# Kernel optimization log

Hardware: AMD Instinct MI355X
Metric: run time of the kernel (lower is better)

## Reference

```python
import jax, jax.numpy as jnp
from jax import lax
import numpy as np

D_MODEL = 1024
BATCH = 8
SEQ = 4096
DEPTH = 2
DEC_BATCH = 4
DEC_SEQ = 8192

HEAD_DIM = 64
N_ATTN_HEADS = 8
ATTN_WIDTH = N_ATTN_HEADS * HEAD_DIM
DILATED_PATTERNS = ((128, 1), (512, 4), (2048, 16))
ROT_DIM = HEAD_DIM // 4
ROPE_THETA = 500000.0
N_DN_HEADS = 4
DN_HEAD_DIM = 128
DN_WIDTH = N_DN_HEADS * DN_HEAD_DIM
CHUNK = 64
CONV_K = 5
D_FF = 2816
IN_WIDTH = 3 * ATTN_WIDTH + 4 * DN_WIDTH + 4 * N_DN_HEADS
MIX_WIDTH = ATTN_WIDTH + DN_WIDTH
N_MOD = 9
EPS = 1e-6


def _rmsnorm(x, w):
    xf = x.astype(jnp.float32)
    y = xf * lax.rsqrt(jnp.mean(xf * xf, axis=-1, keepdims=True) + EPS)
    return (y * w.astype(jnp.float32)).astype(x.dtype)


def _l2norm(x):
    return x * lax.rsqrt(jnp.sum(x * x, axis=-1, keepdims=True) + EPS)


def _partial_rope(x):
    S = x.shape[1]
    half = ROT_DIM // 2
    inv = ROPE_THETA ** (-jnp.arange(half, dtype=jnp.float32) / half)
    ang = jnp.arange(S, dtype=jnp.float32)[:, None] * inv[None, :]
    cos = jnp.cos(ang)[None, :, None, :]
    sin = jnp.sin(ang)[None, :, None, :]
    xr = x[..., :ROT_DIM].astype(jnp.float32)
    x1, x2 = xr[..., :half], xr[..., half:]
    rot = jnp.concatenate([x1 * cos - x2 * sin, x2 * cos + x1 * sin], axis=-1).astype(x.dtype)
    return jnp.concatenate([rot, x[..., ROT_DIM:]], axis=-1)


def _dilated_window_attn(q, k, v, dilation, radius):
    B, S, H, Dh = q.shape
    L = S // dilation
    G = B * dilation

    def to_sub(t):
        return t.reshape(B, L, dilation, H, Dh).transpose(0, 2, 1, 3, 4).reshape(G, L, H, Dh)

    qs, ks, vs = to_sub(q), to_sub(k), to_sub(v)
    nb = -(-L // radius)
    Lp = nb * radius
    qb = jnp.pad(qs, ((0, 0), (0, Lp - L), (0, 0), (0, 0))).reshape(G, nb, radius, H, Dh)

    def kblocks(t):
        tp = jnp.pad(t, ((0, 0), (radius, Lp - L + radius), (0, 0), (0, 0))).reshape(G, nb + 2, radius, H, Dh)
        return jnp.concatenate([tp[:, :-2], tp[:, 1:-1], tp[:, 2:]], axis=2)

    kb, vb = kblocks(ks), kblocks(vs)
    qpos = np.arange(nb)[:, None] * radius + np.arange(radius)[None, :]
    kpos = np.arange(nb)[:, None] * radius - radius + np.arange(3 * radius)[None, :]
    valid = ((kpos[:, None, :] >= 0) & (kpos[:, None, :] < L)
             & (np.abs(qpos[:, :, None] - kpos[:, None, :]) <= radius))

    scores = jnp.einsum('gnqhd,gnkhd->gnhqk', qb, kb).astype(jnp.float32) * (Dh ** -0.5)
    scores = jnp.where(valid[None, :, None], scores, -1e30)
    m = jnp.max(scores, axis=-1, keepdims=True)
    p = jnp.exp(scores - m)
    denom = jnp.sum(p, axis=-1, keepdims=True)
    o = jnp.einsum('gnhqk,gnkhd->gnhqd', p, vb.astype(jnp.float32)) / denom
    lse = (m + jnp.log(denom))[..., 0]

    o = o.transpose(0, 1, 3, 2, 4).reshape(G, Lp, H, Dh)[:, :L]
    o = o.reshape(B, dilation, L, H, Dh).transpose(0, 2, 1, 3, 4).reshape(B, S, H, Dh)
    lse = lse.transpose(0, 1, 3, 2).reshape(G, Lp, H)[:, :L]
    lse = lse.reshape(B, dilation, L, H).transpose(0, 2, 1, 3).reshape(B, S, H)
    return o, lse


def _short_conv(x, w):
    S = x.shape[1]
    pad = CONV_K // 2
    xp = jnp.pad(x, ((0, 0), (pad, pad), (0, 0)))
    y = xp[:, 0:S] * w[0]
    for j in range(1, CONV_K):
        y = y + xp[:, j:j + S] * w[j]
    return jax.nn.silu(y)


def _gated_delta_chunked(q, k, v, g, beta):
    B, S, H, Dk = q.shape
    Dv = v.shape[-1]
    N = S // CHUNK

    def chunks(t):
        return t.reshape(B, N, CHUNK, H, t.shape[-1]).transpose(1, 0, 3, 2, 4)

    qc, kc, vc = chunks(q), chunks(k), chunks(v)
    gc = jnp.cumsum(g.reshape(B, N, CHUNK, H).transpose(1, 0, 3, 2), axis=-1)
    bc = beta.reshape(B, N, CHUNK, H).transpose(1, 0, 3, 2)
    lower = np.tril(np.ones((CHUNK, CHUNK), dtype=bool))
    strict = np.tril(np.ones((CHUNK, CHUNK), dtype=bool), -1)
    decay = jnp.exp(jnp.where(lower, gc[..., :, None] - gc[..., None, :], -jnp.inf))
    kbeta = kc * bc[..., None]
    A = jnp.where(strict, jnp.einsum('nbhid,nbhjd->nbhij', kbeta, kc) * decay, 0.0)
    eye = jnp.eye(CHUNK, dtype=jnp.float32)
    T = lax.linalg.triangular_solve(eye + A, jnp.broadcast_to(eye, A.shape), left_side=True, lower=True)
    u = T @ (vc * bc[..., None])
    w = T @ (kbeta * jnp.exp(gc)[..., None])
    qk = jnp.einsum('nbhid,nbhjd->nbhij', qc, kc) * decay

    def step(state, xs):
        q_i, k_i, u_i, w_i, qk_i, g_i = xs
        v_new = u_i - w_i @ state
        o = (q_i * jnp.exp(g_i)[..., None]) @ state + qk_i @ v_new
        g_last = g_i[..., -1]
        k_dec = k_i * jnp.exp(g_last[..., None] - g_i)[..., None]
        state = state * jnp.exp(g_last)[..., None, None] + jnp.einsum('bhcd,bhce->bhde', k_dec, v_new)
        return state, o

    state0 = jnp.zeros((B, H, Dk, Dv), jnp.float32)
    _, o = lax.scan(step, state0, (qc, kc, u, w, qk, gc))
    return o.transpose(1, 0, 3, 2, 4).reshape(B, S, H, Dv)


def _mixer(h, w_in, conv_w, a_log, dt_bias, dn_norm, w_out):
    B, S, _ = h.shape
    proj = h @ w_in
    aq, ak, av, dn_qkv, z, a, b = jnp.split(
        proj, [ATTN_WIDTH, 2 * ATTN_WIDTH, 3 * ATTN_WIDTH, 3 * ATTN_WIDTH + 3 * DN_WIDTH,
               3 * ATTN_WIDTH + 4 * DN_WIDTH, 3 * ATTN_WIDTH + 4 * DN_WIDTH + 2 * N_DN_HEADS], axis=-1)

    aq = _partial_rope(aq.reshape(B, S, N_ATTN_HEADS, HEAD_DIM))
    ak = _partial_rope(ak.reshape(B, S, N_ATTN_HEADS, HEAD_DIM))
    av = av.reshape(B, S, N_ATTN_HEADS, HEAD_DIM)
    outs, lses = [], []
    for window, dil in DILATED_PATTERNS:
        o_g, lse_g = _dilated_window_attn(aq, ak, av, dil, window // (2 * dil))
        outs.append(o_g)
        lses.append(lse_g)
    wts = jax.nn.softmax(jnp.stack(lses, axis=0), axis=0)
    attn = jnp.sum(wts[..., None] * jnp.stack(outs, axis=0), axis=0)
    attn = attn.reshape(B, S, ATTN_WIDTH).astype(h.dtype)

    qkv = _short_conv(dn_qkv, conv_w).astype(jnp.float32)
    dq, dk, dv = jnp.split(qkv, 3, axis=-1)
    dq = _l2norm(dq.reshape(B, S, N_DN_HEADS, DN_HEAD_DIM)) * (DN_HEAD_DIM ** -0.5)
    dk = _l2norm(dk.reshape(B, S, N_DN_HEADS, DN_HEAD_DIM))
    dv = dv.reshape(B, S, N_DN_HEADS, DN_HEAD_DIM)
    a = a.astype(jnp.float32).reshape(B, S, 2, N_DN_HEADS)
    g = -jnp.exp(a_log.astype(jnp.float32)) * jax.nn.softplus(a + dt_bias.astype(jnp.float32))
    beta = jax.nn.sigmoid(b.astype(jnp.float32).reshape(B, S, 2, N_DN_HEADS))
    o_f = _gated_delta_chunked(dq, dk, dv, g[:, :, 0], beta[:, :, 0])
    flip = lambda t: jnp.flip(t, axis=1)
    o_b = flip(_gated_delta_chunked(flip(dq), flip(dk), flip(dv), flip(g[:, :, 1]), flip(beta[:, :, 1])))
    o = o_f + o_b
    zf = z.astype(jnp.float32).reshape(B, S, N_DN_HEADS, DN_HEAD_DIM)
    o = o * lax.rsqrt(jnp.mean(o * o, axis=-1, keepdims=True) + EPS) * dn_norm.astype(jnp.float32) * jax.nn.silu(zf)
    dn = o.reshape(B, S, DN_WIDTH).astype(h.dtype)

    return jnp.concatenate([attn, dn], axis=-1) @ w_out


def _swiglu(h, w_gate, w_up, w_down):
    return (jax.nn.silu(h @ w_gate) * (h @ w_up)) @ w_down


def _trunk(x, c, ada_w, ada_b, norm_ffn1, ffn1_w_gate, ffn1_w_up, ffn1_w_down, norm_mix, w_in, conv_w,
           a_log, dt_bias, dn_norm, w_out, norm_ffn2, ffn2_w_gate, ffn2_w_up, ffn2_w_down, norm_final):
    sc = jax.nn.silu(c)
    for l in range(DEPTH):
        mod = (sc @ ada_w[l] + ada_b[l])[:, None, :]
        sh1, sc1, gt1, sh2, sc2, gt2, sh3, sc3, gt3 = jnp.split(mod, N_MOD, axis=-1)
        h = _rmsnorm(x, norm_ffn1[l]) * (1 + sc1) + sh1
        x = x + 0.5 * gt1 * _swiglu(h, ffn1_w_gate[l], ffn1_w_up[l], ffn1_w_down[l])
        h = _rmsnorm(x, norm_mix[l]) * (1 + sc2) + sh2
        x = x + gt2 * _mixer(h, w_in[l], conv_w[l], a_log[l], dt_bias[l], dn_norm[l], w_out[l])
        h = _rmsnorm(x, norm_ffn2[l]) * (1 + sc3) + sh3
        x = x + 0.5 * gt3 * _swiglu(h, ffn2_w_gate[l], ffn2_w_up[l], ffn2_w_down[l])
    return _rmsnorm(x, norm_final)


def setup_inputs(seed: int = 0) -> dict:
    key = jax.random.key(seed)
    ks = jax.random.split(key, 24)
    f32 = jnp.float32
    D, F = D_MODEL, D_FF
    nrm = lambda k, shape, scale: jax.random.normal(k, shape, f32) * scale
    gain = lambda k, shape: 1.0 + 0.02 * jax.random.normal(k, shape, f32)
    dt = jnp.exp(jax.random.uniform(ks[13], (DEPTH, 2, N_DN_HEADS), f32, np.log(1e-3), np.log(1e-1)))
    return {
        "x_prompt": nrm(ks[0], (BATCH, SEQ, D), 1.0),
        "x_sample": nrm(ks[1], (DEC_BATCH, DEC_SEQ, D), 1.0),
        "c_prompt": nrm(ks[2], (BATCH, D), 1.0),
        "c_sample": nrm(ks[3], (DEC_BATCH, D), 1.0),
        "ada_w": nrm(ks[4], (DEPTH, D, N_MOD * D), D ** -0.5),
        "ada_b": nrm(ks[5], (DEPTH, N_MOD * D), 0.02),
        "norm_ffn1": gain(ks[6], (DEPTH, D)),
        "ffn1_w_gate": nrm(ks[7], (DEPTH, D, F), D ** -0.5),
        "ffn1_w_up": nrm(ks[8], (DEPTH, D, F), D ** -0.5),
        "ffn1_w_down": nrm(ks[9], (DEPTH, F, D), F ** -0.5),
        "norm_mix": gain(ks[10], (DEPTH, D)),
        "w_in": nrm(ks[11], (DEPTH, D, IN_WIDTH), D ** -0.5),
        "conv_w": nrm(ks[12], (DEPTH, CONV_K, 3 * DN_WIDTH), CONV_K ** -0.5),
        "a_log": jnp.log(jax.random.uniform(ks[14], (DEPTH, 2, N_DN_HEADS), f32, 1.0, 16.0)),
        "dt_bias": dt + jnp.log(-jnp.expm1(-dt)),
        "dn_norm": gain(ks[15], (DEPTH, DN_HEAD_DIM)),
        "w_out": nrm(ks[16], (DEPTH, MIX_WIDTH, D), MIX_WIDTH ** -0.5),
        "norm_ffn2": gain(ks[17], (DEPTH, D)),
        "ffn2_w_gate": nrm(ks[18], (DEPTH, D, F), D ** -0.5),
        "ffn2_w_up": nrm(ks[19], (DEPTH, D, F), D ** -0.5),
        "ffn2_w_down": nrm(ks[20], (DEPTH, F, D), F ** -0.5),
        "norm_final": gain(ks[21], (D,)),
    }


def reference(x_prompt, x_sample, c_prompt, c_sample, ada_w, ada_b, norm_ffn1, ffn1_w_gate, ffn1_w_up,
              ffn1_w_down, norm_mix, w_in, conv_w, a_log, dt_bias, dn_norm, w_out, norm_ffn2, ffn2_w_gate,
              ffn2_w_up, ffn2_w_down, norm_final):
    y_prompt = _trunk(x_prompt, c_prompt, ada_w, ada_b, norm_ffn1, ffn1_w_gate, ffn1_w_up, ffn1_w_down,
                      norm_mix, w_in, conv_w, a_log, dt_bias, dn_norm, w_out, norm_ffn2, ffn2_w_gate,
                      ffn2_w_up, ffn2_w_down, norm_final)
    y_sample = _trunk(x_sample, c_sample, ada_w, ada_b, norm_ffn1, ffn1_w_gate, ffn1_w_up, ffn1_w_down,
                      norm_mix, w_in, conv_w, a_log, dt_bias, dn_norm, w_out, norm_ffn2, ffn2_w_gate,
                      ffn2_w_up, ffn2_w_down, norm_final)
    return (y_prompt, y_sample)
```

## Files before the change

kernel.hip:

```cpp
#include <hip/hip_runtime.h>
#include <hip/hip_cooperative_groups.h>
#include <cstdio>
#include <cstdint>
namespace cg = cooperative_groups;
namespace pg8 {
#define PG8_LAS __attribute__((address_space(3)))
typedef unsigned short bf16_t;
typedef short bf16x8 __attribute__((ext_vector_type(8)));
typedef float f32x4 __attribute__((ext_vector_type(4)));
typedef unsigned u32x4 __attribute__((ext_vector_type(4)));
constexpr int BM = 256, BK = 64, HALF = 128, HTB = HALF * BK * 2  , STAGE_BYTES = 8 * HTB, NXCD = 8, WGM = 8;

__host__ __device__ __forceinline__ int lds_byte(int r, int c) { const int st = (r >> 4) * 2 + (c >> 5), rr = r & 15, cc = c & 31, ob = rr * 64 + cc * 2; return st * 1024 + (ob ^ (((ob >> 9) & 1) << 5)); }
__host__ __device__ __forceinline__ void stage_rc(int b, int& R, int& C) { const int st = b / 1024, sb = b % 1024, swz = sb ^ (((sb >> 9) & 1) << 5); R = (st >> 1) * 16 + swz / 64; C = (st & 1) * 32 + (swz % 64) / 2; }
__host__ __device__ __forceinline__ int perm32(int rho) { const int n = rho >> 4, i = rho & 15; return 8 * (i >> 2) + 4 * n + (i & 3); }

struct Unit { int pm, pn; };
struct Gemm { const bf16_t* A; const bf16_t* Bt; int M, N, K; };

struct StaticOrder {
    int nM, nN, nwg, G, c;
    __host__ __device__ void init(int M, int N, int G_, int c_) { nM = M / BM; nN = N / BM; nwg = nM * nN; G = G_; c = c_; }
    __host__ __device__ bool next(int i, Unit& u) const {
        const long L = (long)i * G + c; if (L >= nwg) return false;
// ... 181 lines not shown
            PG8_BAR; PG8_WAIT_L(0); PG8_MMA(0, 1, At, B1); PG8_BAR;
            PG8_LDA(At, 0, 1); PG8_STAGE(PG8_SA(0, 0), a2, voffA);
            PG8_BAR; PG8_WAIT_L(0); PG8_MMA(1, 0, At, B0); PG8_BAR; PG8_SCHED;
            PG8_STAGE(PG8_SB(0, 1), b2 + hstep, voffB);
            PG8_WAIT_V(6); PG8_BAR; PG8_MMA(1, 1, At, B1); PG8_BAR;
            PG8_LDB(B0, 1, 0); PG8_SCHED; PG8_LDA(At, 1, 0); PG8_STAGE(PG8_SA(0, 1), a2 + hstep, voffA);
            PG8_WAIT_L(8); PG8_BAR; PG8_WAIT_L(0); PG8_MMA(0, 0, At, B0); PG8_BAR; PG8_SCHED;
            PG8_LDB(B1, 1, 1); PG8_STAGE(PG8_SB(1, 0), b3, voffB);
            PG8_BAR; PG8_WAIT_L(0); PG8_MMA(0, 1, At, B1); PG8_BAR;
            PG8_LDA(At, 1, 1); PG8_STAGE(PG8_SA(1, 0), a3, voffA);
            PG8_BAR; PG8_WAIT_L(0); PG8_MMA(1, 0, At, B0); PG8_BAR; PG8_SCHED;
            PG8_STAGE(PG8_SB(1, 1), b3 + hstep, voffB);
            PG8_WAIT_V(6); PG8_BAR; PG8_MMA(1, 1, At, B1); PG8_BAR;
            }
        }
        if constexpr (ALIGN_EPI) { if (wr == 0) PG8_BAR; }
        if constexpr (!Epi::AFTER_DRAIN) { E(acc, cur, wr, wc, fr, fq); S.done(cur); }
        if (!has_next) break;
#pragma unroll
        for (int a = 0; a < 2; ++a)
#pragma unroll
            for (int b = 0; b < 2; ++b)
#pragma unroll
                for (int m = 0; m < 4; ++m)
#pragma unroll
                    for (int n = 0; n < 2; ++n) acc[a][b][m][n] = (f32x4){0.f, 0.f, 0.f, 0.f};
        cur = nxt; cA = nA; cB = nB; ++ui;
        if constexpr (ALIGN_EPI) { if (wr == 1) PG8_BAR; }
    }
    PG8_WAIT_V(0);
    if constexpr (!ALIGN_EPI) { if (wr == 0) PG8_BAR; }
    PG8_BAR;
    if constexpr (Epi::AFTER_DRAIN) { E.fused(acc, cur, wr, wc, fr, fq, lds, wid, lane); S.done(cur); }
#undef PG8_SA
#undef PG8_SB
#undef PG8_STAGE
#undef PG8_LDA
#undef PG8_LDB
#undef PG8_MMA
#undef PG8_WAIT_V
#undef PG8_WAIT_L
#undef PG8_BAR
#undef PG8_SCHED
}
}

#define LAS __attribute__((address_space(3)))
typedef unsigned short bf16;
typedef short bf16x8 __attribute__((ext_vector_type(8)));
typedef short s16x4 __attribute__((ext_vector_type(4)));
typedef float f32x4 __attribute__((ext_vector_type(4)));
typedef unsigned v4u __attribute__((ext_vector_type(4)));
typedef unsigned v2u __attribute__((ext_vector_type(2)));
#define MFMA16(a, b, c) __builtin_amdgcn_mfma_f32_16x16x32_bf16((a), (b), (c), 0, 0, 0)
#define CAT8(lo, hi) __builtin_shufflevector((lo), (hi), 0, 1, 2, 3, 4, 5, 6, 7)
#define LDS_WAIT() asm volatile("s_waitcnt lgkmcnt(0)" ::: "memory")

constexpr int D = 1024, FF = 2816, MH = 32768, NPROJ = 3840, INW = 3600;
constexpr float EPS = 1e-6f;
constexpr size_t MiB = 1u << 20;
constexpr size_t WS_MOD = 1 * MiB, WS_ROPE = 2 * MiB;
constexpr size_t WS_WGU1 = 4 * MiB, WS_WD1 = 15 * MiB, WS_WIN = 15 * MiB + 5632 * 1024, WS_WOUT = 28 * MiB, WS_WGU2 = 30 * MiB, WS_WD2 = 41 * MiB;
constexpr size_t WS_H = 48 * MiB, WS_DQ = 48 * MiB, WS_DK = 80 * MiB, WS_DV = 112 * MiB, WS_OF = 80 * MiB, WS_OB = 112 * MiB;
constexpr size_t WS_ACT = 112 * MiB, WS_PA = 144 * MiB, WS_Z = 240 * MiB, WS_CH = 272 * MiB, WS_PD = 272 * MiB, WS_OG = 272 * MiB, WS_LSE = 368 * MiB, WS_MIX = 374 * MiB;
constexpr size_t WS_AB = 496 * MiB, WS_GB = 498 * MiB, WS_GC = 500 * MiB, WS_END = 501 * MiB;
constexpr int LDS_BYTES = 163840;
constexpr int CHJOB = 57344;

__device__ __forceinline__ float bf2f(unsigned short v) { return __uint_as_float(((unsigned)v) << 16); }
__device__ __forceinline__ float bflo(unsigned w) { return __uint_as_float(w << 16); }
__device__ __forceinline__ float bfhi(unsigned w) { return __uint_as_float(w & 0xffff0000u); }
__device__ __forceinline__ unsigned pk2(float lo, float hi) { return pg8::cvt_pk_bf16(lo, hi); }
__device__ __forceinline__ float opaque_one() { float o = 1.0f; asm volatile("" : "+v"(o)); return o; }
__device__ __forceinline__ float silu(float v) { return v * __builtin_amdgcn_rcpf(1.0f + __expf(-v)); }
__device__ __forceinline__ float wave_sum(float v) {
#pragma unroll
    for (int o = 1; o < 64; o <<= 1) v += __shfl_xor(v, o);
    return v;
}
__device__ __forceinline__ bf16x8 pack8(const f32x4 a, const f32x4 b) {
    v4u w; w.x = pk2(a[0], a[1]); w.y = pk2(a[2], a[3]); w.z = pk2(b[0], b[1]); w.w = pk2(b[2], b[3]);
    return __builtin_bit_cast(bf16x8, w);
}
__device__ __forceinline__ f32x4 ld_bf4(const bf16* p) { const v2u w = *(const v2u*)p; return (f32x4){bflo(w.x), bfhi(w.x), bflo(w.y), bfhi(w.y)}; }

__device__ __forceinline__ void ph_mod(const float* c_prompt, const float* c_sample, const float* ada_w, const float* ada_b, float* MOD, LAS unsigned char* lds) {
    const int tid = pg8::otid(), lane = tid & 63, wave = tid >> 6;
    LAS float* sc = (LAS float*)lds;
    LAS float* red = (LAS float*)(lds + 49152);
    for (int i = tid; i < 12 * 1024; i += 512) { const int b = i >> 10, k = i & 1023; const float v = b < 8 ? c_prompt[b * 1024 + k] : c_sample[(b - 8) * 1024 + k]; sc[i] = silu(v); }
    __syncthreads();
    const int cl = tid & 7, kg = tid >> 3;
    for (int item = blockIdx.x; item < 576; item += gridDim.x) {
        const int layer = item / 288, cg32 = item % 288, col = cg32 * 32 + cl * 4;
        float acc[12][4];
#pragma unroll
        for (int b = 0; b < 12; ++b)
#pragma unroll
            for (int j = 0; j < 4; ++j) acc[b][j] = 0.f;
        const float* wp = ada_w + (size_t)layer * 1024 * 9216 + col;
#pragma unroll 4
        for (int kk = 0; kk < 16; ++kk) { const int k = kg * 16 + kk; const f32x4 w = *(const f32x4*)(wp + (size_t)k * 9216);
#pragma unroll
            for (int b = 0; b < 12; ++b) { const float s = sc[b * 1024 + k];
#pragma unroll
                for (int j = 0; j < 4; ++j) acc[b][j] += s * w[j]; } }
#pragma unroll
        for (int b = 0; b < 12; ++b)
#pragma unroll
            for (int j = 0; j < 4; ++j) { float v = acc[b][j]; v += __shfl_xor(v, 8); v += __shfl_xor(v, 16); v += __shfl_xor(v, 32); if ((lane >> 3) == 0) red[(wave * 8 + cl) * 48 + b * 4 + j] = v; }
        __syncthreads();
        if (tid < 384) { const int b = tid >> 5, c = tid & 31; float s = 0.f;
#pragma unroll
            for (int w = 0; w < 8; ++w) s += red[(w * 8 + (c >> 2)) * 48 + b * 4 + (c & 3)];
            MOD[(size_t)(layer * 12 + b) * 9216 + cg32 * 32 + c] = s + ada_b[layer * 9216 + cg32 * 32 + c]; }
        __syncthreads();
    }
}
__device__ __forceinline__ void ph_rope(float* ROPE) {
    for (int idx = blockIdx.x * 512 + pg8::otid(); idx < 8192 * 8; idx += gridDim.x * 512) {
        const int s = idx >> 3, i = idx & 7;
        const float inv = exp2f(-(float)i * 0.125f * 18.931568569324174f);
        const float ang = (float)s * inv;
        double rev = (double)ang * 0.15915494309189535; rev -= __builtin_rint(rev);
        const float fr = (float)rev;
        ROPE[s * 16 + i] = __builtin_amdgcn_cosf(fr); ROPE[s * 16 + 8 + i] = __builtin_amdgcn_sinf(fr);
    }
}
__device__ __forceinline__ void tr_item(const float* W, int K, int N, bf16* WT, int k0, int n0, int dst_row0, LAS float* scr, int lane) {
#pragma unroll 8
    for (int i = 0; i < 32; ++i) { const int kk = 2 * i + (lane >> 5), n = n0 + (lane & 31); scr[kk * 33 + (lane & 31)] = (n < N) ? W[(size_t)(k0 + kk) * N + n] : 0.f; }
    LDS_WAIT();
    const int c = lane & 7;
#pragma unroll
    for (int j = 0; j < 4; ++j) { const int n = (lane >> 3) + 8 * j; const LAS float* s = scr + (8 * c) * 33 + n;
        v4u o; o.x = pk2(s[0 * 33], s[1 * 33]); o.y = pk2(s[2 * 33], s[3 * 33]); o.z = pk2(s[4 * 33], s[5 * 33]); o.w = pk2(s[6 * 33], s[7 * 33]);
        *(v4u*)(WT + (size_t)(dst_row0 + n) * K + k0 + 8 * c) = o; }
    LDS_WAIT();
}
__device__ __forceinline__ void ph_wconv(const float* wg1, const float* wu1, const float* wd1, const float* wg2, const float* wu2, const float* wd2, const float* win, const float* wout,
                                         int layer, unsigned char* ws, LAS unsigned char* lds) {
    const int tid_ = pg8::otid(), lane = tid_ & 63, wave = tid_ >> 6;
    LAS float* scr = (LAS float*)(lds + wave * 16384);
    const int gw = blockIdx.x * 8 + wave, NGW = gridDim.x * 8;
    constexpr int I_GU = 16 * 88, I_DN = 44 * 32, I_IN = 16 * 120, I_OUT = 16 * 32;
    constexpr int NIT = 6 * I_GU + I_IN + I_OUT;
    static_assert(I_DN == I_GU, "item counts");
    for (int it = gw; it < NIT; it += NGW) {
        int r = it;
        if (r < 6 * I_GU) {
            const int which = r / I_GU; r -= which * I_GU;
            const int f = which / 3, t = which % 3;
            if (t < 2) { const float* W = (f ? (t ? wu2 : wg2) : (t ? wu1 : wg1)) + (size_t)layer * D * FF; bf16* WT = (bf16*)(ws + (f ? WS_WGU2 : WS_WGU1));
                const int kb = r / 88, nb = r % 88, n0 = nb * 32; tr_item(W, D, FF, WT, kb * 64, n0, (n0 >> 7) * 256 + t * 128 + (n0 & 127), scr, lane); }
            else { const float* W = (f ? wd2 : wd1) + (size_t)layer * D * FF; bf16* WT = (bf16*)(ws + (f ? WS_WD2 : WS_WD1));
                const int kb = r / 32, nb = r % 32; tr_item(W, FF, D, WT, kb * 64, nb * 32, nb * 32, scr, lane); }
            continue;
        }
        r -= 6 * I_GU;
        if (r < I_IN) { const int kb = r / 120, nb = r % 120; tr_item(win + (size_t)layer * D * INW, D, INW, (bf16*)(ws + WS_WIN), kb * 64, nb * 32, nb * 32, scr, lane); continue; }
        r -= I_IN;
        { const int kb = r / 32, nb = r % 32; tr_item(wout + (size_t)layer * D * D, D, D, (bf16*)(ws + WS_WOUT), kb * 64, nb * 32, nb * 32, scr, lane); }
    }
}
__device__ __forceinline__ void ph_norm(const float* x, const float* nw, const float* modl, int sb, int half, bf16* H) {
    const int tid_ = pg8::otid(), lane = tid_ & 63, wave = tid_ >> 6;
// ... 172 lines not shown
                for (int rg = 0; rg < 4; ++rg) { const int j = 16 * jt + 4 * g + rg; o[rg] = (j < i) ? bi * c[rg] * __expf(gi - gj[rg]) : 0.f; }
                *(LAS f32x4*)(Al + i * 68 + 16 * jt + 4 * g) = o; } }
        unsigned char* chb = CH + (size_t)job * CHJOB;
        bf16* UT = (bf16*)chb; bf16* Wm = (bf16*)(chb + 16384); bf16* KT = (bf16*)(chb + 32768); bf16* QK = (bf16*)(chb + 49152);
#pragma unroll
        for (int it = 0; it < 4; ++it) { const int i = 16 * it + l15; const float gi = gcs[i];
            bf16x8 qfr[4];
#pragma unroll
            for (int ks = 0; ks < 4; ++ks) qfr[ks] = *(const bf16x8*)(DQ + (size_t)TOK(i) * 512 + h * 128 + 32 * ks + 8 * g);
#pragma unroll
            for (int jt = 0; jt < 4; ++jt) { v2u out = {0u, 0u};
                if (jt <= it) { f32x4 c = {0.f, 0.f, 0.f, 0.f};
#pragma unroll
                    for (int ks = 0; ks < 4; ++ks) c = MFMA16(kf[jt][ks], qfr[ks], c);
                    const f32x4 gj = *(const LAS f32x4*)(gcs + 16 * jt + 4 * g); f32x4 o;
#pragma unroll
                    for (int rg = 0; rg < 4; ++rg) { const int j = 16 * jt + 4 * g + rg; o[rg] = (j <= i) ? c[rg] * __expf(gi - gj[rg]) : 0.f; }
                    out.x = pk2(o[0], o[1]); out.y = pk2(o[2], o[3]); }
                *(v2u*)(QK + i * 64 + 16 * jt + 4 * g) = out; } }
        LDS_WAIT();
        float t[64];
#pragma unroll
        for (int i = 0; i < 64; ++i) { float a0 = 0.f, a1 = 0.f, a2 = 0.f, a3 = 0.f;
#pragma unroll
            for (int j4 = 0; j4 * 4 < i; ++j4) { const f32x4 a = *(const LAS f32x4*)(Al + i * 68 + 4 * j4);
                if (4 * j4 + 0 < i) a0 += a[0] * t[4 * j4 + 0];
                if (4 * j4 + 1 < i) a1 += a[1] * t[4 * j4 + 1];
                if (4 * j4 + 2 < i) a2 += a[2] * t[4 * j4 + 2];
                if (4 * j4 + 3 < i) a3 += a[3] * t[4 * j4 + 3]; }
            t[i] = ((lane == i) ? 1.f : 0.f) - ((a0 + a1) + (a2 + a3)); }
        const float bc = bts[lane], ec = bc * __expf(gcs[lane]);
        LDS_WAIT();
#pragma unroll
        for (int i = 0; i < 64; ++i) { const unsigned w = pk2(t[i] * bc, t[i] * ec); TP[i * 64 + lane] = (bf16)(w & 0xffffu); TPP[i * 64 + lane] = (bf16)(w >> 16); }
        LDS_WAIT();
        bf16x8 tf[4][2];
#pragma unroll
        for (int mt = 0; mt < 4; ++mt)
#pragma unroll
            for (int ks = 0; ks < 2; ++ks) tf[mt][ks] = *(const LAS bf16x8*)(TP + (16 * mt + l15) * 64 + 32 * ks + 8 * g);
        for (int nt = 0; nt < 8; ++nt) {
            bf16x8 vf[2];
#pragma unroll
            for (int ks = 0; ks < 2; ++ks)
#pragma unroll
                for (int e = 0; e < 8; ++e) vf[ks][e] = (short)DV[(size_t)TOK(32 * ks + 8 * g + e) * 512 + h * 128 + 16 * nt + l15];
#pragma unroll
            for (int mt = 0; mt < 4; ++mt) { f32x4 c = {0.f, 0.f, 0.f, 0.f};
#pragma unroll
                for (int ks = 0; ks < 2; ++ks) c = MFMA16(tf[mt][ks], vf[ks], c);
                c *= one;
                v2u w; w.x = pk2(c[0], c[1]); w.y = pk2(c[2], c[3]); *(v2u*)(UT + (16 * nt + l15) * 64 + 16 * mt + 4 * g) = w; }
        }
#pragma unroll
        for (int mt = 0; mt < 4; ++mt)
#pragma unroll
            for (int ks = 0; ks < 2; ++ks) tf[mt][ks] = *(const LAS bf16x8*)(TPP + (16 * mt + l15) * 64 + 32 * ks + 8 * g);
        for (int dt = 0; dt < 8; ++dt) {
            bf16x8 kt[2];
#pragma unroll
            for (int ks = 0; ks < 2; ++ks) {
#pragma unroll
                for (int e = 0; e < 8; ++e) kt[ks][e] = (short)DK[(size_t)TOK(32 * ks + 8 * g + e) * 512 + h * 128 + 16 * dt + l15];
                *(bf16x8*)(KT + (16 * dt + l15) * 64 + 32 * ks + 8 * g) = kt[ks]; }
#pragma unroll
            for (int mt = 0; mt < 4; ++mt) { f32x4 c = {0.f, 0.f, 0.f, 0.f};
#pragma unroll
                for (int ks = 0; ks < 2; ++ks) c = MFMA16(kt[ks], tf[mt][ks], c);
                c *= one;
                v2u w; w.x = pk2(c[0], c[1]); w.y = pk2(c[2], c[3]); *(v2u*)(Wm + (16 * mt + l15) * 128 + 16 * dt + 4 * g) = w; }
        }
        LDS_WAIT();
    }
}
#define TOKN(c, nn) (seqbase + (dir ? (S - 1 - (64 * (nn) + (c))) : (64 * (nn) + (c))))
constexpr int SC_PW = 288, SC_PK = 160;
constexpr int SC_W = 0, SC_Q = 64 * SC_PW, SC_QK = 2 * 64 * SC_PW, SC_KT = SC_QK + 64 * SC_PK, SC_GC = SC_KT + 128 * SC_PK, SC_BUF = SC_GC + 256;
static_assert(2 * SC_BUF + 4 * 5120 <= LDS_BYTES - 256, "scan LDS image");
__device__ __forceinline__ void ph_scan(const bf16* DQ, const unsigned char* CH, const float* GC, bf16* OF, bf16* OB, int S, int lgS, int half, LAS unsigned char* lds) {
    const int wave = __builtin_amdgcn_readfirstlane(pg8::otid() >> 6);
    const float one = opaque_one();
#define SC_BAR() do { asm volatile("s_waitcnt lgkmcnt(0)" ::: "memory"); __builtin_amdgcn_s_barrier(); asm volatile("" ::: "memory"); } while (0)
    const int nchain = half ? 32 : 64, cps = S >> 6;
    for (int chain = blockIdx.x; chain < nchain; chain += gridDim.x) {
        const int dir = chain & 1, h = (chain >> 1) & 3, seq = chain >> 3, seqbase = seq << lgS;
        __syncthreads();
        if (wave >= 4) {
            const int lt = pg8::otid() - 256;
            const int wr0 = lt >> 4, wc = lt & 15, kr0 = lt >> 3, kc = lt & 7;
            v4u rwA[4], rqA[4], rkA[2], rtA[4], rwB[4], rqB[4], rkB[2], rtB[4]; f32x4 rgA = {0.f, 0.f, 0.f, 0.f}, rgB = rgA;
#define SC_LD(rw, rq, rk, rt, rg, n_) do { const int nn_ = (n_); const int job = ((seq * cps + nn_) << 3) | (h << 1) | dir; const unsigned char* chb = CH + (size_t)job * CHJOB; \
                const bf16* Wm_ = (const bf16*)(chb + 16384); const bf16* KT_ = (const bf16*)(chb + 32768); const bf16* QK_ = (const bf16*)(chb + 49152); \
                _Pragma("unroll") for (int k = 0; k < 4; ++k) { rw[k] = *(const v4u*)(Wm_ + (wr0 + 16 * k) * 128 + wc * 8); rq[k] = *(const v4u*)(DQ + (size_t)TOKN(wr0 + 16 * k, nn_) * 512 + h * 128 + wc * 8); rt[k] = *(const v4u*)(KT_ + (kr0 + 32 * k) * 64 + kc * 8); } \
                _Pragma("unroll") for (int k = 0; k < 2; ++k) rk[k] = *(const v4u*)(QK_ + (kr0 + 32 * k) * 64 + kc * 8); \
                if (lt < 16) rg = *(const f32x4*)(GC + (size_t)job * 64 + 4 * lt); } while (0)
#define SC_ST(rw, rq, rk, rt, rg, n_) do { LAS unsigned char* b_ = lds + ((n_) & 1) * SC_BUF; \
                _Pragma("unroll") for (int k = 0; k < 4; ++k) { *(LAS v4u*)(b_ + SC_W + (wr0 + 16 * k) * SC_PW + wc * 16) = rw[k]; *(LAS v4u*)(b_ + SC_Q + (wr0 + 16 * k) * SC_PW + wc * 16) = rq[k]; *(LAS v4u*)(b_ + SC_KT + (kr0 + 32 * k) * SC_PK + kc * 16) = rt[k]; } \
                _Pragma("unroll") for (int k = 0; k < 2; ++k) *(LAS v4u*)(b_ + SC_QK + (kr0 + 32 * k) * SC_PK + kc * 16) = rk[k]; \
                if (lt < 16) *(LAS f32x4*)(b_ + SC_GC + 16 * lt) = rg; } while (0)
            SC_LD(rwA, rqA, rkA, rtA, rgA, 0);
            for (int n = 0; n < cps; n += 2) {
                SC_LD(rwB, rqB, rkB, rtB, rgB, n + 1);
                SC_ST(rwA, rqA, rkA, rtA, rgA, n);
                SC_BAR();
                if (n + 2 < cps) SC_LD(rwA, rqA, rkA, rtA, rgA, n + 2);
                SC_ST(rwB, rqB, rkB, rtB, rgB, n + 1);
                SC_BAR();
            }
#undef SC_LD
#undef SC_ST
            SC_BAR();
        } else {
            const int tidc = pg8::otid(), lane = tidc & 63, l15 = lane & 15, g = lane >> 4;
            const int dv0 = wave * 32;
            LAS unsigned char* ost = lds + 2 * SC_BUF + wave * 5120;
            bf16* OX = dir ? OB : OF;
            f32x4 St[8][2];
#pragma unroll
            for (int t = 0; t < 8; ++t) { St[t][0] = (f32x4){0.f, 0.f, 0.f, 0.f}; St[t][1] = St[t][0]; }
            v2u utA[4][2];
#define SC_UT(UT__, n_) do { const int jb_ = ((seq * cps + (n_)) << 3) | (h << 1) | dir; const bf16* UT_ = (const bf16*)(CH + (size_t)jb_ * CHJOB); \
                _Pragma("unroll") for (int mt = 0; mt < 4; ++mt) _Pragma("unroll") for (int nt = 0; nt < 2; ++nt) UT__[mt][nt] = *(const v2u*)(UT_ + (dv0 + 16 * nt + l15) * 64 + 16 * mt + 4 * g); } while (0)
            SC_UT(utA, 0);
            SC_BAR();
#define SC_FRAG(p_) CAT8(*(const LAS s16x4*)(p_), *(const LAS s16x4*)((p_) + 32))
            for (int n = 0; n < cps; ++n) {
                const LAS unsigned char* buf = lds + (n & 1) * SC_BUF;
                const LAS float* gcl = (const LAS float*)(buf + SC_GC);
                const float glast = gcl[63];
                bf16x8 sb[4][2];
#pragma unroll
                for (int ks = 0; ks < 4; ++ks)
#pragma unroll
                    for (int nt = 0; nt < 2; ++nt) sb[ks][nt] = pack8(St[2 * ks][nt] * one, St[2 * ks + 1][nt] * one);
                f32x4 vnew[4][2];
#pragma unroll
                for (int mt = 0; mt < 4; ++mt) { const LAS unsigned char* wrow = buf + SC_W + (16 * mt + l15) * SC_PW + 8 * g;
                    bf16x8 wf[4];
#pragma unroll
                    for (int ks = 0; ks < 4; ++ks) wf[ks] = SC_FRAG(wrow + 64 * ks);
                    __builtin_amdgcn_sched_barrier(0);
                    f32x4 ws0 = {0.f, 0.f, 0.f, 0.f}, ws1 = ws0;
#pragma unroll
                    for (int ks = 0; ks < 4; ++ks) { ws0 = MFMA16(wf[ks], sb[ks][0], ws0); ws1 = MFMA16(wf[ks], sb[ks][1], ws1); }
                    vnew[mt][0] = (f32x4){bflo(utA[mt][0].x), bfhi(utA[mt][0].x), bflo(utA[mt][0].y), bfhi(utA[mt][0].y)} - ws0;
                    vnew[mt][1] = (f32x4){bflo(utA[mt][1].x), bfhi(utA[mt][1].x), bflo(utA[mt][1].y), bfhi(utA[mt][1].y)} - ws1;
                    __builtin_amdgcn_sched_barrier(0);
                }
                if (n + 1 < cps) SC_UT(utA, n + 1);
                bf16x8 vb[2][2], vbs[2][2];
#pragma unroll
                for (int k2 = 0; k2 < 2; ++k2)
#pragma unroll
                    for (int nt = 0; nt < 2; ++nt) vb[k2][nt] = pack8(vnew[2 * k2][nt], vnew[2 * k2 + 1][nt]);
#pragma unroll
                for (int mt = 0; mt < 4; ++mt) { const LAS unsigned char* qrow = buf + SC_Q + (16 * mt + l15) * SC_PW + 8 * g; const LAS unsigned char* qkrow = buf + SC_QK + (16 * mt + l15) * SC_PK + 8 * g;
                    bf16x8 qf[4], kf2[2];
#pragma unroll
                    for (int ks = 0; ks < 4; ++ks) qf[ks] = SC_FRAG(qrow + 64 * ks);
#pragma unroll
                    for (int k2 = 0; k2 < 2; ++k2) kf2[k2] = SC_FRAG(qkrow + 64 * k2);
                    const f32x4 gv = *(const LAS f32x4*)(gcl + 16 * mt + 4 * g);
                    __builtin_amdgcn_sched_barrier(0);
                    f32x4 o0 = {0.f, 0.f, 0.f, 0.f}, o1 = o0;
#pragma unroll
                    for (int ks = 0; ks < 4; ++ks) { o0 = MFMA16(qf[ks], sb[ks][0], o0); o1 = MFMA16(qf[ks], sb[ks][1], o1); }
#pragma unroll
                    for (int rg = 0; rg < 4; ++rg) { const float e = __expf(gv[rg]); o0[rg] *= e; o1[rg] *= e; }
#pragma unroll
                    for (int k2 = 0; k2 < 2; ++k2) { o0 = MFMA16(kf2[k2], vb[k2][0], o0); o1 = MFMA16(kf2[k2], vb[k2][1], o1); }
#pragma unroll
                    for (int rg = 0; rg < 4; ++rg) { LAS bf16* osp = (LAS bf16*)(ost + (16 * mt + 4 * g + rg) * 80) + l15;
                        osp[0] = (bf16)(pk2(o0[rg] * one, 0.f) & 0xffffu); osp[16] = (bf16)(pk2(o1[rg] * one, 0.f) & 0xffffu); }
                    __builtin_amdgcn_sched_barrier(0); }
                const float eg = __expf(glast);
#pragma unroll
                for (int mt = 0; mt < 4; ++mt) { const f32x4 gv = *(const LAS f32x4*)(gcl + 16 * mt + 4 * g);
#pragma unroll
                    for (int rg = 0; rg < 4; ++rg) { const float f = __expf(glast - gv[rg]); vnew[mt][0][rg] *= f; vnew[mt][1][rg] *= f; } }
#pragma unroll
                for (int k2 = 0; k2 < 2; ++k2)
#pragma unroll
                    for (int nt = 0; nt < 2; ++nt) vbs[k2][nt] = pack8(vnew[2 * k2][nt], vnew[2 * k2 + 1][nt]);
#pragma unroll
                for (int tp = 0; tp < 4; ++tp) { bf16x8 kt4[2][2];
#pragma unroll
                    for (int tt = 0; tt < 2; ++tt) { const LAS unsigned char* ktrow = buf + SC_KT + (16 * (2 * tp + tt) + l15) * SC_PK + 8 * g; kt4[tt][0] = SC_FRAG(ktrow); kt4[tt][1] = SC_FRAG(ktrow + 64); }
                    __builtin_amdgcn_sched_barrier(0);
#pragma unroll
                    for (int tt = 0; tt < 2; ++tt) { const int t = 2 * tp + tt; St[t][0] *= eg; St[t][1] *= eg;
#pragma unroll
                        for (int k2 = 0; k2 < 2; ++k2) { St[t][0] = MFMA16(kt4[tt][k2], vbs[k2][0], St[t][0]); St[t][1] = MFMA16(kt4[tt][k2], vbs[k2][1], St[t][1]); } }
                    __builtin_amdgcn_sched_barrier(0); }
                asm volatile("s_waitcnt lgkmcnt(0)" ::: "memory");
#pragma unroll
                for (int j = 0; j < 4; ++j) { const int c_ = (lane >> 2) + 16 * j; const v4u ov = *(const LAS v4u*)(ost + c_ * 80 + (lane & 3) * 16);
                    *(v4u*)(OX + (size_t)TOKN(c_, n) * 512 + h * 128 + dv0 + (lane & 3) * 8) = ov; }
                SC_BAR();
            }
#undef SC_FRAG
#undef SC_UT
        }
    }
#undef SC_BAR
#undef TOKN
#undef TOK
}
__device__ __forceinline__ void ph_post(const bf16* OG, const float* LSE, const bf16* OF, const bf16* OB, const bf16* Z, const float* dn_norm, bf16* MIX) {
    const int tid_ = pg8::otid(), lane = tid_ & 63, wave = tid_ >> 6;
    const int gw = blockIdx.x * 8 + wave, NGW = gridDim.x * 8;
    f32x4 nw0 = *(const f32x4*)(dn_norm + (lane & 15) * 8), nw1 = *(const f32x4*)(dn_norm + (lane & 15) * 8 + 4);
    for (int t = gw; t < MH; t += NGW) {
        {   const int hd = lane >> 3;
            const float l0 = LSE[((size_t)0 * MH + t) * 8 + hd], l1 = LSE[((size_t)1 * MH + t) * 8 + hd], l2 = LSE[((size_t)2 * MH + t) * 8 + hd];
            const float mx = fmaxf(l0, fmaxf(l1, l2));
            float w0 = __expf(l0 - mx), w1 = __expf(l1 - mx), w2 = __expf(l2 - mx); const float inv = 1.0f / (w0 + w1 + w2); w0 *= inv; w1 *= inv; w2 *= inv;
            const v4u a = *(const v4u*)(OG + ((size_t)0 * MH + t) * 512 + lane * 8), b = *(const v4u*)(OG + ((size_t)1 * MH + t) * 512 + lane * 8), c = *(const v4u*)(OG + ((size_t)2 * MH + t) * 512 + lane * 8);
            v4u o;
#pragma unroll
            for (int e = 0; e < 4; ++e) o[e] = pk2(w0 * bflo(a[e]) + w1 * bflo(b[e]) + w2 * bflo(c[e]), w0 * bfhi(a[e]) + w1 * bfhi(b[e]) + w2 * bfhi(c[e]));
            *(v4u*)(MIX + (size_t)t * 1024 + lane * 8) = o; }
        {   const v4u a = *(const v4u*)(OF + (size_t)t * 512 + lane * 8), b = *(const v4u*)(OB + (size_t)t * 512 + lane * 8), z = *(const v4u*)(Z + (size_t)t * 512 + lane * 8);
            float ov[8]; float ss = 0.f;
#pragma unroll
            for (int e = 0; e < 4; ++e) { ov[2 * e] = bflo(a[e]) + bflo(b[e]); ov[2 * e + 1] = bfhi(a[e]) + bfhi(b[e]); ss += ov[2 * e] * ov[2 * e] + ov[2 * e + 1] * ov[2 * e + 1]; }
            ss += __shfl_xor(ss, 1); ss += __shfl_xor(ss, 2); ss += __shfl_xor(ss, 4); ss += __shfl_xor(ss, 8);
            const float rs = __builtin_amdgcn_rsqf(ss * (1.0f / 128.0f) + EPS);
            v4u o;
#pragma unroll
            for (int e = 0; e < 4; ++e) { const float n0 = (e < 2) ? nw0[2 * e] : nw1[2 * e - 4], n1 = (e < 2) ? nw0[2 * e + 1] : nw1[2 * e - 3];
                o[e] = pk2(ov[2 * e] * rs * n0 * silu(bflo(z[e])), ov[2 * e + 1] * rs * n1 * silu(bfhi(z[e]))); }
            *(v4u*)(MIX + (size_t)t * 1024 + 512 + lane * 8) = o; }
    }
}
#define XB_TMO      128
#define XB_XCNT(j)  (256  + 64 * (j))
#define XB_XSUB(j)  (1280 + 64 * (j))
#define XB_XGEN(j)  (2304 + 64 * (j))
#define XB_TOP      3328
#define XB_TOPGEN   3392
#define XCD_BAR_WORDS 3456
#define XB_SPIN_CAP (1u << 18)

__device__ __forceinline__ unsigned xb_ld(unsigned* p)              { return __hip_atomic_load(p, __ATOMIC_RELAXED, __HIP_MEMORY_SCOPE_AGENT); }
__device__ __forceinline__ unsigned xb_add(unsigned* p, unsigned v) { return __hip_atomic_fetch_add(p, v, __ATOMIC_RELAXED, __HIP_MEMORY_SCOPE_AGENT); }
__device__ __forceinline__ unsigned xb_xcc_id() { return (unsigned)__builtin_amdgcn_s_getreg((3 << 11) | 20) & 0xFu; }
#define XB_SPIN(cond, bar) do { unsigned _sp = 0; while (cond) { __builtin_amdgcn_s_sleep(1); \
    if ((++_sp & 255u) == 0u) { if (xb_ld(&(bar)[XB_TMO])) break; if (_sp > XB_SPIN_CAP) { atomicAdd(&(bar)[XB_TMO], 1u); break; } } } } while (0)

struct XcdBarrier {
    unsigned* bar; unsigned x;
    volatile LAS unsigned* st;
};

__device__ __forceinline__ XcdBarrier xcd_barrier_post(unsigned* bar, volatile LAS unsigned* st) {
    XcdBarrier b; b.bar = bar; b.x = xb_xcc_id(); b.st = st;
    if (threadIdx.x == 0) (void)xb_add(&bar[XB_XCNT(b.x)], 1u);
    return b;
}
__device__ __forceinline__ void xcd_barrier_complete(unsigned* bar, unsigned x, unsigned& nloc, unsigned& nx) {
    const unsigned G = gridDim.x * gridDim.y * gridDim.z;
    unsigned sum, cnt, mine, sp = 0u;
    for (;;) {
        sum = 0u; cnt = 0u; mine = 0u;
#pragma unroll
        for (unsigned j = 0; j < 16; ++j) { const unsigned c = xb_ld(&bar[XB_XCNT(j)]); sum += c; cnt += (c > 0u) ? 1u : 0u; mine = (j == x) ? c : mine; }
        if (sum == G) break;
        __builtin_amdgcn_s_sleep(1);
        if ((++sp & 255u) == 0u) { if (xb_ld(&bar[XB_TMO])) break; if (sp > XB_SPIN_CAP) { atomicAdd(&bar[XB_TMO], 1u); break; } }
    }
    nloc = mine > 0u ? mine : 1u; nx = cnt > 0u ? cnt : 1u;
}

__device__ __forceinline__ void xcd_barrier(const XcdBarrier& b) {
    asm volatile("s_waitcnt vmcnt(0)" ::: "memory");
    __syncthreads();
    if (threadIdx.x == 0) {
        unsigned* bar = b.bar;
        __builtin_amdgcn_s_waitcnt(0);
        unsigned nloc = b.st[0], nx = b.st[1];
// ... 130 lines not shown
```

Before: 9.644 ms.

## Split DeltaNet scan chains across two value-column halves with prefetch and direct stores

The chunked DeltaNet scan now splits each chain's value dimension into two parts handled by separate blocks, doubling the number of work units and halving per-wave state. The LDS staging layout is permuted so that MFMA fragments load as single 16-byte reads, and the operand order of the output MFMAs is swapped so results can be written straight to global memory instead of going through an LDS transpose. The loader waves also issue touch loads several chunks ahead to warm the cache, and the next chunk's U tile is fetched earlier. The gains depend on whether enough blocks exist to use the extra parallelism. The cost is redundant reads of the W, Q and K tiles by both halves.

Result: faster. 9.056 ms (-6.1%).

```diff
diff --git a/kernel.hip b/kernel.hip
--- a/kernel.hip
+++ b/kernel.hip
@@ -287,6 +287,10 @@
     v4u w; w.x = pk2(a[0], a[1]); w.y = pk2(a[2], a[3]); w.z = pk2(b[0], b[1]); w.w = pk2(b[2], b[3]);
     return __builtin_bit_cast(bf16x8, w);
 }
+__device__ __forceinline__ bf16x8 pack8cv(const f32x4 a, const f32x4 b) {
+    v4u w; w.x = pg8::cvt_pk_bf16_cv(a[0], a[1]); w.y = pg8::cvt_pk_bf16_cv(a[2], a[3]); w.z = pg8::cvt_pk_bf16_cv(b[0], b[1]); w.w = pg8::cvt_pk_bf16_cv(b[2], b[3]);
+    return __builtin_bit_cast(bf16x8, w);
+}
 __device__ __forceinline__ f32x4 ld_bf4(const bf16* p) { const v2u w = *(const v2u*)p; return (f32x4){bflo(w.x), bfhi(w.x), bflo(w.y), bfhi(w.y)}; }
 
 __device__ __forceinline__ void ph_mod(const float* c_prompt, const float* c_sample, const float* ada_w, const float* ada_b, float* MOD, LAS unsigned char* lds) {
@@ -625,120 +629,124 @@
     const float one = opaque_one();
 #define SC_BAR() do { asm volatile("s_waitcnt lgkmcnt(0)" ::: "memory"); __builtin_amdgcn_s_barrier(); asm volatile("" ::: "memory"); } while (0)
     const int nchain = half ? 32 : 64, cps = S >> 6;
-    for (int chain = blockIdx.x; chain < nchain; chain += gridDim.x) {
+    for (int ub = blockIdx.x; ub < 2 * nchain; ub += gridDim.x) {
+        const int chain = (ub & 7) + 8 * (ub >> 4), part = (ub >> 3) & 1;
         const int dir = chain & 1, h = (chain >> 1) & 3, seq = chain >> 3, seqbase = seq << lgS;
         __syncthreads();
         if (wave >= 4) {
             const int lt = pg8::otid() - 256;
             const int wr0 = lt >> 4, wc = lt & 15, kr0 = lt >> 3, kc = lt & 7;
+            const int woff = (wc >> 2) * 64 + (wc & 1) * 32 + ((wc >> 1) & 1) * 8, koff = (kc >> 2) * 64 + (kc & 1) * 32 + ((kc >> 1) & 1) * 8;
             v4u rwA[4], rqA[4], rkA[2], rtA[4], rwB[4], rqB[4], rkB[2], rtB[4]; f32x4 rgA = {0.f, 0.f, 0.f, 0.f}, rgB = rgA;
 #define SC_LD(rw, rq, rk, rt, rg, n_) do { const int nn_ = (n_); const int job = ((seq * cps + nn_) << 3) | (h << 1) | dir; const unsigned char* chb = CH + (size_t)job * CHJOB; \
                 const bf16* Wm_ = (const bf16*)(chb + 16384); const bf16* KT_ = (const bf16*)(chb + 32768); const bf16* QK_ = (const bf16*)(chb + 49152); \
                 _Pragma("unroll") for (int k = 0; k < 4; ++k) { rw[k] = *(const v4u*)(Wm_ + (wr0 + 16 * k) * 128 + wc * 8); rq[k] = *(const v4u*)(DQ + (size_t)TOKN(wr0 + 16 * k, nn_) * 512 + h * 128 + wc * 8); rt[k] = *(const v4u*)(KT_ + (kr0 + 32 * k) * 64 + kc * 8); } \
                 _Pragma("unroll") for (int k = 0; k < 2; ++k) rk[k] = *(const v4u*)(QK_ + (kr0 + 32 * k) * 64 + kc * 8); \
                 if (lt < 16) rg = *(const f32x4*)(GC + (size_t)job * 64 + 4 * lt); } while (0)
+#define SC_ST8(dst_, v_) do { LAS unsigned char* d_ = (dst_); *(LAS v2u*)d_ = (v2u){(v_).x, (v_).y}; *(LAS v2u*)(d_ + 16) = (v2u){(v_).z, (v_).w}; } while (0)
 #define SC_ST(rw, rq, rk, rt, rg, n_) do { LAS unsigned char* b_ = lds + ((n_) & 1) * SC_BUF; \
-                _Pragma("unroll") for (int k = 0; k < 4; ++k) { *(LAS v4u*)(b_ + SC_W + (wr0 + 16 * k) * SC_PW + wc * 16) = rw[k]; *(LAS v4u*)(b_ + SC_Q + (wr0 + 16 * k) * SC_PW + wc * 16) = rq[k]; *(LAS v4u*)(b_ + SC_KT + (kr0 + 32 * k) * SC_PK + kc * 16) = rt[k]; } \
-                _Pragma("unroll") for (int k = 0; k < 2; ++k) *(LAS v4u*)(b_ + SC_QK + (kr0 + 32 * k) * SC_PK + kc * 16) = rk[k]; \
+                _Pragma("unroll") for (int k = 0; k < 4; ++k) { SC_ST8(b_ + SC_W + (wr0 + 16 * k) * SC_PW + woff, rw[k]); SC_ST8(b_ + SC_Q + (wr0 + 16 * k) * SC_PW + woff, rq[k]); SC_ST8(b_ + SC_KT + (kr0 + 32 * k) * SC_PK + koff, rt[k]); } \
+                _Pragma("unroll") for (int k = 0; k < 2; ++k) SC_ST8(b_ + SC_QK + (kr0 + 32 * k) * SC_PK + koff, rk[k]); \
                 if (lt < 16) *(LAS f32x4*)(b_ + SC_GC + 16 * lt) = rg; } while (0)
+            unsigned pfa = 0u, t00 = 0u, t01 = 0u, t02 = 0u, t10 = 0u, t11 = 0u, t12 = 0u, t20 = 0u, t21 = 0u, t22 = 0u, t30 = 0u, t31 = 0u, t32 = 0u;
+#define SC_TOUCH(p0_, p1_, p2_, n_) do { const int nn_ = (n_); pfa += p0_ + p1_ + p2_; if (nn_ < cps) { const int jb_ = ((seq * cps + nn_) << 3) | (h << 1) | dir; const unsigned* cb_ = (const unsigned*)(CH + (size_t)jb_ * CHJOB); \
+                p0_ = cb_[lt * 32]; if (lt < 192) p1_ = cb_[(lt + 256) * 32]; if (lt < 128) p2_ = *(const unsigned*)(DQ + (size_t)TOKN(lt >> 1, nn_) * 512 + h * 128 + (lt & 1) * 64); } } while (0)
             SC_LD(rwA, rqA, rkA, rtA, rgA, 0);
-            for (int n = 0; n < cps; n += 2) {
-                SC_LD(rwB, rqB, rkB, rtB, rgB, n + 1);
-                SC_ST(rwA, rqA, rkA, rtA, rgA, n);
-                SC_BAR();
-                if (n + 2 < cps) SC_LD(rwA, rqA, rkA, rtA, rgA, n + 2);
-                SC_ST(rwB, rqB, rkB, rtB, rgB, n + 1);
-                SC_BAR();
+            SC_TOUCH(t10, t11, t12, 1); SC_TOUCH(t20, t21, t22, 2); SC_TOUCH(t30, t31, t32, 3);
+            for (int n = 0; n < cps; n += 4) {
+                SC_LD(rwB, rqB, rkB, rtB, rgB, n + 1); SC_TOUCH(t00, t01, t02, n + 4); SC_ST(rwA, rqA, rkA, rtA, rgA, n); SC_BAR();
+                SC_LD(rwA, rqA, rkA, rtA, rgA, n + 2); SC_TOUCH(t10, t11, t12, n + 5); SC_ST(rwB, rqB, rkB, rtB, rgB, n + 1); SC_BAR();
+                SC_LD(rwB, rqB, rkB, rtB, rgB, n + 3); SC_TOUCH(t20, t21, t22, n + 6); SC_ST(rwA, rqA, rkA, rtA, rgA, n + 2); SC_BAR();
+                if (n + 4 < cps) SC_LD(rwA, rqA, rkA, rtA, rgA, n + 4); SC_TOUCH(t30, t31, t32, n + 7); SC_ST(rwB, rqB, rkB, rtB, rgB, n + 3); SC_BAR();
             }
+            pfa += t00 + t01 + t02 + t10 + t11 + t12 + t20 + t21 + t22 + t30 + t31 + t32;
+            if (pfa == 0x9e3779b9u && lt == 100000) OF[0] = (bf16)pfa;
+#undef SC_TOUCH
 #undef SC_LD
 #undef SC_ST
+#undef SC_ST8
             SC_BAR();
         } else {
             const int tidc = pg8::otid(), lane = tidc & 63, l15 = lane & 15, g = lane >> 4;
-            const int dv0 = wave * 32;
-            LAS unsigned char* ost = lds + 2 * SC_BUF + wave * 5120;
+            const int dv0 = part * 64 + wave * 16;
             bf16* OX = dir ? OB : OF;
-            f32x4 St[8][2];
-#pragma unroll
-            for (int t = 0; t < 8; ++t) { St[t][0] = (f32x4){0.f, 0.f, 0.f, 0.f}; St[t][1] = St[t][0]; }
-            v2u utA[4][2];
+            f32x4 St[8];
+#pragma unroll
+            for (int t = 0; t < 8; ++t) St[t] = (f32x4){0.f, 0.f, 0.f, 0.f};
+            v2u utA[4], utN[4];
 #define SC_UT(UT__, n_) do { const int jb_ = ((seq * cps + (n_)) << 3) | (h << 1) | dir; const bf16* UT_ = (const bf16*)(CH + (size_t)jb_ * CHJOB); \
-                _Pragma("unroll") for (int mt = 0; mt < 4; ++mt) _Pragma("unroll") for (int nt = 0; nt < 2; ++nt) UT__[mt][nt] = *(const v2u*)(UT_ + (dv0 + 16 * nt + l15) * 64 + 16 * mt + 4 * g); } while (0)
+                _Pragma("unroll") for (int mt = 0; mt < 4; ++mt) UT__[mt] = *(const v2u*)(UT_ + (dv0 + l15) * 64 + 16 * mt + 4 * g); } while (0)
             SC_UT(utA, 0);
             SC_BAR();
-#define SC_FRAG(p_) CAT8(*(const LAS s16x4*)(p_), *(const LAS s16x4*)((p_) + 32))
+#define SC_FRAG(p_) (*(const LAS bf16x8*)(p_))
             for (int n = 0; n < cps; ++n) {
                 const LAS unsigned char* buf = lds + (n & 1) * SC_BUF;
                 const LAS float* gcl = (const LAS float*)(buf + SC_GC);
+                if (n + 1 < cps) SC_UT(utN, n + 1);
                 const float glast = gcl[63];
-                bf16x8 sb[4][2];
-#pragma unroll
-                for (int ks = 0; ks < 4; ++ks)
-#pragma unroll
-                    for (int nt = 0; nt < 2; ++nt) sb[ks][nt] = pack8(St[2 * ks][nt] * one, St[2 * ks + 1][nt] * one);
-                f32x4 vnew[4][2];
-#pragma unroll
-                for (int mt = 0; mt < 4; ++mt) { const LAS unsigned char* wrow = buf + SC_W + (16 * mt + l15) * SC_PW + 8 * g;
-                    bf16x8 wf[4];
-#pragma unroll
-                    for (int ks = 0; ks < 4; ++ks) wf[ks] = SC_FRAG(wrow + 64 * ks);
+                bf16x8 sb[4];
+#pragma unroll
+                for (int ks = 0; ks < 4; ++ks) sb[ks] = pack8cv(St[2 * ks], St[2 * ks + 1]);
+                f32x4 vnew[4];
+#pragma unroll
+                for (int mp = 0; mp < 2; ++mp) { bf16x8 wf[2][4];
+#pragma unroll
+                    for (int mm = 0; mm < 2; ++mm) { const LAS unsigned char* wrow = buf + SC_W + (16 * (2 * mp + mm) + l15) * SC_PW + 16 * g;
+#pragma unroll
+                        for (int ks = 0; ks < 4; ++ks) wf[mm][ks] = SC_FRAG(wrow + 64 * ks); }
                     __builtin_amdgcn_sched_barrier(0);
                     f32x4 ws0 = {0.f, 0.f, 0.f, 0.f}, ws1 = ws0;
 #pragma unroll
-                    for (int ks = 0; ks < 4; ++ks) { ws0 = MFMA16(wf[ks], sb[ks][0], ws0); ws1 = MFMA16(wf[ks], sb[ks][1], ws1); }
-                    vnew[mt][0] = (f32x4){bflo(utA[mt][0].x), bfhi(utA[mt][0].x), bflo(utA[mt][0].y), bfhi(utA[mt][0].y)} - ws0;
-                    vnew[mt][1] = (f32x4){bflo(utA[mt][1].x), bfhi(utA[mt][1].x), bflo(utA[mt][1].y), bfhi(utA[mt][1].y)} - ws1;
+                    for (int ks = 0; ks < 4; ++ks) { ws0 = MFMA16(wf[0][ks], sb[ks], ws0); ws1 = MFMA16(wf[1][ks], sb[ks], ws1); }
+                    vnew[2 * mp] = (f32x4){bflo(utA[2 * mp].x), bfhi(utA[2 * mp].x), bflo(utA[2 * mp].y), bfhi(utA[2 * mp].y)} - ws0;
+                    vnew[2 * mp + 1] = (f32x4){bflo(utA[2 * mp + 1].x), bfhi(utA[2 * mp + 1].x), bflo(utA[2 * mp + 1].y), bfhi(utA[2 * mp + 1].y)} - ws1;
                     __builtin_amdgcn_sched_barrier(0);
                 }
-                if (n + 1 < cps) SC_UT(utA, n + 1);
-                bf16x8 vb[2][2], vbs[2][2];
-#pragma unroll
-                for (int k2 = 0; k2 < 2; ++k2)
-#pragma unroll
-                    for (int nt = 0; nt < 2; ++nt) vb[k2][nt] = pack8(vnew[2 * k2][nt], vnew[2 * k2 + 1][nt]);
-#pragma unroll
-                for (int mt = 0; mt < 4; ++mt) { const LAS unsigned char* qrow = buf + SC_Q + (16 * mt + l15) * SC_PW + 8 * g; const LAS unsigned char* qkrow = buf + SC_QK + (16 * mt + l15) * SC_PK + 8 * g;
-                    bf16x8 qf[4], kf2[2];
-#pragma unroll
-                    for (int ks = 0; ks < 4; ++ks) qf[ks] = SC_FRAG(qrow + 64 * ks);
-#pragma unroll
-                    for (int k2 = 0; k2 < 2; ++k2) kf2[k2] = SC_FRAG(qkrow + 64 * k2);
-                    const f32x4 gv = *(const LAS f32x4*)(gcl + 16 * mt + 4 * g);
+                bf16x8 vb[2], vbs[2];
+#pragma unroll
+                for (int k2 = 0; k2 < 2; ++k2) vb[k2] = pack8(vnew[2 * k2], vnew[2 * k2 + 1]);
+#pragma unroll
+                for (int mp = 0; mp < 2; ++mp) { bf16x8 qf[2][4], kf2[2][2]; float egi[2];
+#pragma unroll
+                    for (int mm = 0; mm < 2; ++mm) { const int mt = 2 * mp + mm; const LAS unsigned char* qrow = buf + SC_Q + (16 * mt + l15) * SC_PW + 16 * g; const LAS unsigned char* qkrow = buf + SC_QK + (16 * mt + l15) * SC_PK + 16 * g;
+#pragma unroll
+                        for (int ks = 0; ks < 4; ++ks) qf[mm][ks] = SC_FRAG(qrow + 64 * ks);
+#pragma unroll
+                        for (int k2 = 0; k2 < 2; ++k2) kf2[mm][k2] = SC_FRAG(qkrow + 64 * k2);
+                        egi[mm] = __expf(gcl[16 * mt + l15]); }
                     __builtin_amdgcn_sched_barrier(0);
                     f32x4 o0 = {0.f, 0.f, 0.f, 0.f}, o1 = o0;
 #pragma unroll
-                    for (int ks = 0; ks < 4; ++ks) { o0 = MFMA16(qf[ks], sb[ks][0], o0); o1 = MFMA16(qf[ks], sb[ks][1], o1); }
-#pragma unroll
-                    for (int rg = 0; rg < 4; ++rg) { const float e = __expf(gv[rg]); o0[rg] *= e; o1[rg] *= e; }
-#pragma unroll
-                    for (int k2 = 0; k2 < 2; ++k2) { o0 = MFMA16(kf2[k2], vb[k2][0], o0); o1 = MFMA16(kf2[k2], vb[k2][1], o1); }
-#pragma unroll
-                    for (int rg = 0; rg < 4; ++rg) { LAS bf16* osp = (LAS bf16*)(ost + (16 * mt + 4 * g + rg) * 80) + l15;
-                        osp[0] = (bf16)(pk2(o0[rg] * one, 0.f) & 0xffffu); osp[16] = (bf16)(pk2(o1[rg] * one, 0.f) & 0xffffu); }
+                    for (int ks = 0; ks < 4; ++ks) { o0 = MFMA16(sb[ks], qf[0][ks], o0); o1 = MFMA16(sb[ks], qf[1][ks], o1); }
+                    o0 *= egi[0]; o1 *= egi[1];
+#pragma unroll
+                    for (int k2 = 0; k2 < 2; ++k2) { o0 = MFMA16(vb[k2], kf2[0][k2], o0); o1 = MFMA16(vb[k2], kf2[1][k2], o1); }
+                    o0 *= one; o1 *= one;
+                    v2u w0, w1; w0.x = pk2(o0[0], o0[1]); w0.y = pk2(o0[2], o0[3]); w1.x = pk2(o1[0], o1[1]); w1.y = pk2(o1[2], o1[3]);
+                    *(v2u*)(OX + (size_t)TOKN(16 * (2 * mp) + l15, n) * 512 + h * 128 + dv0 + 4 * g) = w0;
+                    *(v2u*)(OX + (size_t)TOKN(16 * (2 * mp + 1) + l15, n) * 512 + h * 128 + dv0 + 4 * g) = w1;
                     __builtin_amdgcn_sched_barrier(0); }
                 const float eg = __expf(glast);
 #pragma unroll
                 for (int mt = 0; mt < 4; ++mt) { const f32x4 gv = *(const LAS f32x4*)(gcl + 16 * mt + 4 * g);
 #pragma unroll
-                    for (int rg = 0; rg < 4; ++rg) { const float f = __expf(glast - gv[rg]); vnew[mt][0][rg] *= f; vnew[mt][1][rg] *= f; } }
-#pragma unroll
-                for (int k2 = 0; k2 < 2; ++k2)
-#pragma unroll
-                    for (int nt = 0; nt < 2; ++nt) vbs[k2][nt] = pack8(vnew[2 * k2][nt], vnew[2 * k2 + 1][nt]);
-#pragma unroll
-                for (int tp = 0; tp < 4; ++tp) { bf16x8 kt4[2][2];
-#pragma unroll
-                    for (int tt = 0; tt < 2; ++tt) { const LAS unsigned char* ktrow = buf + SC_KT + (16 * (2 * tp + tt) + l15) * SC_PK + 8 * g; kt4[tt][0] = SC_FRAG(ktrow); kt4[tt][1] = SC_FRAG(ktrow + 64); }
+                    for (int rg = 0; rg < 4; ++rg) vnew[mt][rg] *= __expf(glast - gv[rg]); }
+#pragma unroll
+                for (int k2 = 0; k2 < 2; ++k2) vbs[k2] = pack8(vnew[2 * k2], vnew[2 * k2 + 1]);
+#pragma unroll
+                for (int tp = 0; tp < 2; ++tp) { bf16x8 kt4[4][2];
+#pragma unroll
+                    for (int tt = 0; tt < 4; ++tt) { const LAS unsigned char* ktrow = buf + SC_KT + (16 * (4 * tp + tt) + l15) * SC_PK + 16 * g; kt4[tt][0] = SC_FRAG(ktrow); kt4[tt][1] = SC_FRAG(ktrow + 64); }
                     __builtin_amdgcn_sched_barrier(0);
 #pragma unroll
-                    for (int tt = 0; tt < 2; ++tt) { const int t = 2 * tp + tt; St[t][0] *= eg; St[t][1] *= eg;
-#pragma unroll
-                        for (int k2 = 0; k2 < 2; ++k2) { St[t][0] = MFMA16(kt4[tt][k2], vbs[k2][0], St[t][0]); St[t][1] = MFMA16(kt4[tt][k2], vbs[k2][1], St[t][1]); } }
+                    for (int tt = 0; tt < 4; ++tt) St[4 * tp + tt] *= eg;
+#pragma unroll
+                    for (int k2 = 0; k2 < 2; ++k2)
+#pragma unroll
+                        for (int tt = 0; tt < 4; ++tt) St[4 * tp + tt] = MFMA16(kt4[tt][k2], vbs[k2], St[4 * tp + tt]);
                     __builtin_amdgcn_sched_barrier(0); }
-                asm volatile("s_waitcnt lgkmcnt(0)" ::: "memory");
-#pragma unroll
-                for (int j = 0; j < 4; ++j) { const int c_ = (lane >> 2) + 16 * j; const v4u ov = *(const LAS v4u*)(ost + c_ * 80 + (lane & 3) * 16);
-                    *(v4u*)(OX + (size_t)TOKN(c_, n) * 512 + h * 128 + dv0 + (lane & 3) * 8) = ov; }
+#pragma unroll
+                for (int mt = 0; mt < 4; ++mt) utA[mt] = utN[mt];
                 SC_BAR();
             }
 #undef SC_FRAG
```
